# Kernel tuning notes

Hardware: AMD Instinct MI355X
Metric: run time of the kernel (lower is better)

The kernel has to match this reference:

```python
import math
import jax, jax.numpy as jnp
from jax import lax

D_MODEL = 1024
BATCH = 8
SEQ = 2048
DEPTH = 2
DEC_BATCH = 128
DEC_SEQ = 1
PAST_LEN = 16384

N_EVEN = (DEPTH + 1) // 2
N_ODD = DEPTH // 2
RMS_EPS = 1e-6
NORM_EPS = 1e-5

RET_HEADS = 4
RET_DK = D_MODEL // RET_HEADS // 2
RET_DV = D_MODEL // RET_HEADS
RET_QK_WIDTH = RET_HEADS * RET_DK
RET_V_WIDTH = RET_HEADS * RET_DV
RET_CHUNK = 128
ROPE_BASE = 10000.0

S5_GROUP = 16
S5_WIDTH = D_MODEL
S5_GROUPS = S5_WIDTH // S5_GROUP
S5_STATE = 64
S5_DT_MIN = 1e-3
S5_DT_MAX = 1e-1

HG_HEAD_DIM = 128
HG_WIDTH = D_MODEL
HG_HEADS = HG_WIDTH // HG_HEAD_DIM
HG_CHUNK = 64

MIX0_WIDTH = RET_V_WIDTH + S5_WIDTH
IN0_WIDTH = 2 * RET_QK_WIDTH + 2 * RET_V_WIDTH + 2 * S5_WIDTH
SPLIT0 = (RET_QK_WIDTH, 2 * RET_QK_WIDTH, 2 * RET_QK_WIDTH + RET_V_WIDTH,
          2 * RET_QK_WIDTH + 2 * RET_V_WIDTH, 2 * RET_QK_WIDTH + 2 * RET_V_WIDTH + S5_WIDTH)
IN1_WIDTH = 4 * HG_WIDTH


def rms_norm(x, w):
    x32 = x.astype(jnp.float32)
    y = x32 * lax.rsqrt(jnp.mean(x32 * x32, axis=-1, keepdims=True) + RMS_EPS)
    return y.astype(x.dtype) * w


def head_group_norm(o, w):
    mu = jnp.mean(o, axis=-1, keepdims=True)
    c = o - mu
    y = c * lax.rsqrt(jnp.mean(c * c, axis=-1, keepdims=True) + NORM_EPS)
    return y.reshape(o.shape[0], o.shape[1], -1) * w.astype(jnp.float32)


def head_rms_norm(o, w):
    y = o * lax.rsqrt(jnp.mean(o * o, axis=-1, keepdims=True) + RMS_EPS)
    return y.reshape(o.shape[0], o.shape[1], -1) * w.astype(jnp.float32)


def rotary(x, pos):
    half = x.shape[-1] // 2
    inv = ROPE_BASE ** (-jnp.arange(half, dtype=jnp.float32) / half)
    ang = pos.astype(jnp.float32)[:, None] * inv[None, :]
    cos = jnp.cos(ang)[None, :, None, :]
    sin = jnp.sin(ang)[None, :, None, :]
    x1, x2 = x[..., :half], x[..., half:]
    return jnp.concatenate([x1 * cos - x2 * sin, x1 * sin + x2 * cos], axis=-1)


def retention(q, k, v, s0):
    bsz, t, nh, _ = q.shape
    dv = v.shape[-1]
    blk = math.gcd(t, RET_CHUNK)
    nblk = t // blk
    log_gamma = jnp.log1p(-jnp.exp2(-5.0 - jnp.arange(nh, dtype=jnp.float32)))
    idx = jnp.arange(blk, dtype=jnp.float32)
    diff = idx[:, None] - idx[None, :]
    decay_mask = jnp.where(diff >= 0, jnp.exp(log_gamma[:, None, None] * jnp.maximum(diff, 0.0)), 0.0)
    q_decay = jnp.exp(log_gamma[:, None] * (idx + 1.0))[:, :, None]
    k_decay = jnp.exp(log_gamma[:, None] * (blk - 1.0 - idx))[:, :, None]
    blk_decay = jnp.exp(log_gamma * blk)[:, None, None]

    def to_blocks(a):
        return a.reshape(bsz, nblk, blk, nh, a.shape[-1]).transpose(1, 0, 3, 2, 4)

    def step(s, inp):
        qb, kb, vb = inp
        scores = jnp.einsum('bhld,bhmd->bhlm', qb, kb) * decay_mask
        o = (jnp.einsum('bhlm,bhme->bhle', scores, vb)
             + jnp.einsum('bhld,bhde->bhle', qb * q_decay, s))
        s = blk_decay * s + jnp.einsum('bhld,bhle->bhde', kb * k_decay, vb)
        return s, o

    s, o = lax.scan(step, s0, (to_blocks(q), to_blocks(k), to_blocks(v)))
    o = o.transpose(1, 0, 3, 2, 4).reshape(bsz, t, nh, dv)
    return o, s


def s5_scan(u, lam_re, lam_im, log_dt, b_re, b_im, c_re, c_im, d_skip, s0_re, s0_im):
    bsz, t, w = u.shape
    f32 = jnp.float32
    lam_re = lam_re.astype(f32); lam_im = lam_im.astype(f32)
    b_re = b_re.astype(f32); b_im = b_im.astype(f32)
    c_re = c_re.astype(f32); c_im = c_im.astype(f32)
    ug = u.reshape(bsz, t, S5_GROUPS, S5_GROUP).transpose(1, 0, 2, 3)
    dt = jnp.exp(log_dt.astype(f32))[:, None]
    mag = jnp.exp(lam_re * dt)
    ang = lam_im * dt
    lb_re = mag * jnp.cos(ang)
    lb_im = mag * jnp.sin(ang)
    nr = lb_re - 1.0
    den = lam_re * lam_re + lam_im * lam_im
    fac_re = (nr * lam_re + lb_im * lam_im) / den
    fac_im = (lb_im * lam_re - nr * lam_im) / den
    bb_re = fac_re[..., None] * b_re - fac_im[..., None] * b_im
    bb_im = fac_re[..., None] * b_im + fac_im[..., None] * b_re
    x_re = jnp.einsum('tbgc,gpc->tbgp', ug, bb_re)
    x_im = jnp.einsum('tbgc,gpc->tbgp', ug, bb_im)
    s0_re = s0_re.astype(f32); s0_im = s0_im.astype(f32)
    x_re = x_re.at[0].add(lb_re * s0_re - lb_im * s0_im)
    x_im = x_im.at[0].add(lb_re * s0_im + lb_im * s0_re)
    a_re = jnp.broadcast_to(lb_re, (t, 1, S5_GROUPS, S5_STATE))
    a_im = jnp.broadcast_to(lb_im, (t, 1, S5_GROUPS, S5_STATE))

    def combine(e1, e2):
        a1r, a1i, b1r, b1i = e1
        a2r, a2i, b2r, b2i = e2
        return (a2r * a1r - a2i * a1i, a2r * a1i + a2i * a1r,
                a2r * b1r - a2i * b1i + b2r, a2r * b1i + a2i * b1r + b2i)

    _, _, h_re, h_im = lax.associative_scan(combine, (a_re, a_im, x_re, x_im), axis=0)
    y = jnp.einsum('tbgp,gcp->tbgc', h_re, c_re) - jnp.einsum('tbgp,gcp->tbgc', h_im, c_im)
    y = y.transpose(1, 0, 2, 3).reshape(bsz, t, w) + d_skip.astype(f32) * u
    return y, h_re[-1], h_im[-1]


def hgrn2_chunkwise(q, log_f, k, i, s0):
    bsz, t, nh, dk = q.shape
    blk = math.gcd(t, HG_CHUNK)
    nblk = t // blk
    causal = jnp.tril(jnp.ones((blk, blk), dtype=bool))[:, :, None]

    def to_blocks(a):
        return a.reshape(bsz, nblk, blk, nh, a.shape[-1]).transpose(1, 0, 3, 2, 4)

    def step(s, inp):
        qb, fb, kb, ib = inp
        cum = jnp.cumsum(fb, axis=2)
        rel = cum[:, :, :, None, :] - cum[:, :, None, :, :]
        wdec = jnp.exp(jnp.where(causal, rel, -jnp.inf))
        att = jnp.einsum('bhld,bhlmd,bhmd->bhlm', qb, wdec, kb)
        o = (jnp.einsum('bhlm,bhme->bhle', att, ib)
             + jnp.einsum('bhld,bhde->bhle', qb * jnp.exp(cum), s))
        last = cum[:, :, -1:, :]
        s = (jnp.exp(last[:, :, 0, :])[..., None] * s
             + jnp.einsum('bhld,bhle->bhde', kb * jnp.exp(last - cum), ib))
        return s, o

    s, o = lax.scan(step, s0, (to_blocks(q), to_blocks(log_f), to_blocks(k), to_blocks(i)))
    o = o.transpose(1, 0, 3, 2, 4).reshape(bsz, t, nh, dk)
    return o, s


def hgrn_lower_bound(p, layer):
    sm = jax.nn.softmax(p.astype(jnp.float32), axis=0)
    return (jnp.cumsum(sm, axis=0) - sm[0])[layer]


def even_mixer(h, pos, s_ret, s5_re0, s5_im0, w_in, gn_w, lam_re, lam_im, log_dt,
               b_re, b_im, c_re, c_im, d_skip, glu_w, glu_b, w_out):
    bsz, t, _ = h.shape
    f32 = jnp.float32
    z = h @ w_in
    q, k, v, g_a, u, g_b = jnp.split(z, SPLIT0, axis=-1)
    q = rotary(q.astype(f32).reshape(bsz, t, RET_HEADS, RET_DK), pos)
    k = rotary(k.astype(f32).reshape(bsz, t, RET_HEADS, RET_DK), pos) * (RET_DK ** -0.5)
    v = v.astype(f32).reshape(bsz, t, RET_HEADS, RET_DV)
    o_ret, s_ret_new = retention(q, k, v, s_ret.astype(f32))
    a_out = head_group_norm(o_ret, gn_w).astype(h.dtype) * jax.nn.silu(g_a)
    y5, s5_re_new, s5_im_new = s5_scan(u.astype(f32), lam_re, lam_im, log_dt, b_re, b_im,
                                       c_re, c_im, d_skip, s5_re0, s5_im0)
    y5 = jax.nn.gelu(y5).astype(h.dtype)
    y5 = y5 * jax.nn.sigmoid(y5 @ glu_w + glu_b)
    b_out = y5 * jax.nn.silu(g_b)
    out = jnp.concatenate([a_out, b_out], axis=-1) @ w_out
    return out, s_ret_new, s5_re_new, s5_im_new


def odd_mixer(h, s_hg, lower_bound, w_in, norm_w, w_out):
    bsz, t, _ = h.shape
    f32 = jnp.float32
    z = h @ w_in
    q, f_raw, i, g = jnp.split(z, 4, axis=-1)
    q = jax.nn.silu(q.astype(f32))
    f_gate = lower_bound + (1.0 - lower_bound) * jax.nn.sigmoid(f_raw.astype(f32))
    log_f = jnp.log(f_gate)
    k = 1.0 - f_gate
    shp = (bsz, t, HG_HEADS, HG_HEAD_DIM)
    o, s_new = hgrn2_chunkwise(q.reshape(shp), log_f.reshape(shp), k.reshape(shp),
                               i.astype(f32).reshape(shp), s_hg.astype(f32))
    o = head_rms_norm(o, norm_w).astype(h.dtype) * jax.nn.silu(g)
    return o @ w_out, s_new


def trunk(x, pos, ret_s, s5r_s, s5i_s, hg_s, weights):
    (norm_w, final_norm_w, w_in0, ret_gn_w, s5_lam_re, s5_lam_im, s5_log_dt, s5_b_re, s5_b_im,
     s5_c_re, s5_c_im, s5_d, s5_glu_w, s5_glu_b, w_out0, w_in1, hg_lower_bounds, hg_norm_w, w_out1) = weights
    new_ret, new_s5r, new_s5i, new_hg = [], [], [], []
    for layer in range(DEPTH):
        h = rms_norm(x, norm_w[layer])
        if layer % 2 == 0:
            e = layer // 2
            mix, sr, s5r, s5i = even_mixer(h, pos, ret_s[e], s5r_s[e], s5i_s[e], w_in0[e], ret_gn_w[e],
                                           s5_lam_re[e], s5_lam_im[e], s5_log_dt[e], s5_b_re[e], s5_b_im[e],
                                           s5_c_re[e], s5_c_im[e], s5_d[e], s5_glu_w[e], s5_glu_b[e], w_out0[e])
            new_ret.append(sr.astype(x.dtype))
            new_s5r.append(s5r.astype(x.dtype))
            new_s5i.append(s5i.astype(x.dtype))
        else:
            o_idx = layer // 2
            lb = hgrn_lower_bound(hg_lower_bounds, layer)
            mix, sh = odd_mixer(h, hg_s[o_idx], lb, w_in1[o_idx], hg_norm_w[o_idx], w_out1[o_idx])
            new_hg.append(sh.astype(x.dtype))
        x = x + mix
    y = rms_norm(x, final_norm_w)
    return y, jnp.stack(new_ret), jnp.stack(new_s5r), jnp.stack(new_s5i), jnp.stack(new_hg)


def setup_inputs(seed: int = 0) -> dict:
    key = jax.random.key(seed)
    ks = jax.random.split(key, 32)
    f32 = jnp.float32

    def nrm(k, shape, scale):
        return jax.random.normal(k, shape, f32) * scale

    n_idx = jnp.arange(S5_STATE, dtype=f32)
    return {
# ... rest of the reference not shown
```

## Files before the change

### kernel.hip

```cpp
#include <hip/hip_runtime.h>
#include <hip/hip_cooperative_groups.h>
#include <cstdio>
namespace cg = cooperative_groups;

#ifndef PH_MAX
#define PH_MAX 13
#endif
#ifndef COOP
#define COOP 1
#endif

typedef unsigned short bf16_t;
typedef short bf16x8 __attribute__((ext_vector_type(8)));
typedef float f32x4 __attribute__((ext_vector_type(4)));
typedef unsigned u32x4 __attribute__((ext_vector_type(4)));
typedef unsigned u32x2 __attribute__((ext_vector_type(2)));
#define LAS __attribute__((address_space(3)))
#define DEVI __device__ __forceinline__

constexpr int TT = 2048, NBP = 8, MP = 16384, MS = 128, DM = 1024;
constexpr size_t MiB = (size_t)1 << 20;
constexpr size_t O_YP = 0, O_YS = 16777216, O_RETP = 16908288, O_RETS = 17956864, O_S5RP = 34734080, O_S5IP = 34766848,
                 O_S5RS = 34799616, O_S5IS = 35323904, O_HGP = 35848192, O_HGS = 36896768;
constexpr size_t WS_WIN0T = 0, WS_BT1 = 10 * MiB, WS_KT = 18 * MiB, WS_WGLUT = 34 * MiB, WS_WOUT0T = 36 * MiB, WS_WIN1T = 40 * MiB,
// ... 273 lines not shown
        for (int ai = 0; ai < 2; ++ai) {
            if (smp && ai) break;
#pragma unroll
            for (int m = 0; m < 4; ++m) {
                const size_t token = (size_t)u.pm * 256 + ai * 128 + wr * 64 + m * 16 + fr;
                float s = 0.f;
#pragma unroll
                for (int bj = 0; bj < 2; ++bj)
#pragma unroll
                    for (int n = 0; n < 2; ++n) {
                        const int col = u.pn * 256 + bj * 128 + wc * 32 + n * 16 + fq * 4;
                        const f32x4 v = acc[ai][bj][m][n] + *(const f32x4*)(res + token * 1024 + col);
                        *(f32x4*)(dst + token * 1024 + col) = v;
                        if (l0) *(u32x2*)(dstb + token * 1024 + col) = pack4(v);
                        s += v[0] * v[0] + v[1] * v[1] + v[2] * v[2] + v[3] * v[3];
                    }
                s += __shfl_xor(s, 16); s += __shfl_xor(s, 32);
                if (fq == 0) ssq[((size_t)u.pn * MP + token) * 4 + wc] = s;
            }
        }
    } else if (kind == K_Q1 || kind == K_F || kind == K_G1) {
        const float* ssq = (const float*)(ws + WS_SSQ1);
        const float* lb = (const float*)(ws + WS_LB);
#pragma unroll
        for (int ai = 0; ai < 2; ++ai)
#pragma unroll
            for (int m = 0; m < 4; ++m) {
                const size_t token = (size_t)u.pm * 256 + ai * 128 + wr * 64 + m * 16 + fr;
                const float r = row_rstd16(ssq, token);
#pragma unroll
                for (int bj = 0; bj < 2; ++bj)
#pragma unroll
                    for (int n = 0; n < 2; ++n) {
                        const int cl = (u.pn & 3) * 256 + bj * 128 + wc * 32 + n * 16 + fq * 4;
                        f32x4 v = acc[ai][bj][m][n] * r;
                        if (kind == K_F) {
                            const f32x4 l = *(const f32x4*)(lb + cl);
#pragma unroll
                            for (int i = 0; i < 4; ++i) v[i] = __logf(l[i] + (1.f - l[i]) * sigm(v[i]));
                            *(f32x4*)((float*)(ws + WS_CUM) + token * 1024 + cl) = v;
                        } else {
                            v[0] = silu_(v[0]); v[1] = silu_(v[1]); v[2] = silu_(v[2]); v[3] = silu_(v[3]);
                            *(u32x2*)((bf16_t*)(ws + (kind == K_Q1 ? WS_Q1 : WS_SG1)) + token * 1024 + cl) = pack4(v);
                        }
                    }
            }
    } else if (kind == K_SIN1) {
        const float* ssq = (const float*)(ws + WS_SSQ1S);
        const float* lb = (const float*)(ws + WS_LB);
        float* z1 = (float*)(ws + WS_Z1S);
#pragma unroll
        for (int m = 0; m < 4; ++m) {
            const size_t row = wr * 64 + m * 16 + fr;
            const float r = row_rstd16(ssq, row);
            const int ty = u.pn >> 2;
#pragma unroll
            for (int bj = 0; bj < 2; ++bj)
#pragma unroll
                for (int n = 0; n < 2; ++n) {
                    const int cl = (u.pn & 3) * 256 + bj * 128 + wc * 32 + n * 16 + fq * 4;
                    f32x4 v = acc[0][bj][m][n] * r;
                    if (ty == 1) { const f32x4 l = *(const f32x4*)(lb + cl);
#pragma unroll
                        for (int i = 0; i < 4; ++i) v[i] = l[i] + (1.f - l[i]) * sigm(v[i]); }
                    else if (ty != 2) { v[0] = silu_(v[0]); v[1] = silu_(v[1]); v[2] = silu_(v[2]); v[3] = silu_(v[3]); }
                    *(f32x4*)(z1 + row * 4096 + ty * 1024 + cl) = v;
                }
        }
    }
}

DEVI void gemm_phase(const int TIDX, LAS unsigned char* lds, const int K, const int lda, const int ldb, const bool ga, const Sched S, const Params& P) {
    const int tid = TIDX, wid = __builtin_amdgcn_readfirstlane(tid >> 6), lane = tid & 63, wr = wid >> 2, wc = wid & 3, fr = lane & 15, fq = lane >> 4;
    const int nt = K / BK;
    unsigned voffA[2], voffB[2];
#pragma unroll
    for (int i = 0; i < 2; ++i) { int R, C; stage_rc(tid * 16 + i * 8192, R, C); voffA[i] = ga ? (unsigned)(R * 32 + (C >> 4) * (MP * 32) + (C & 15) * 2) : (unsigned)(R * lda + C) * 2u; voffB[i] = (unsigned)(R * ldb + C) * 2u; }
    const size_t kstep = (size_t)(BK * 2), kstepA = ga ? (size_t)4 * MP * 32 : kstep;
    const size_t hstepA = ga ? (size_t)HALF * 32 : (size_t)HALF * lda * 2, hstepB = (size_t)HALF * ldb * 2;
    const unsigned ldsw = (unsigned)wid * 1024u;
    const int aoff = lds_byte(wr * 64 + fr, fq * 8), boff = lds_byte(wc * 32 + fr, fq * 8);
#define PG8_SA(b, h) (((b) * 2 + (h)) * HTB)
#define PG8_SB(b, h) ((4 + (b) * 2 + (h)) * HTB)
#define PG8_STAGE(bufoff, gbase, voff) do { _Pragma("unroll") for (int _i = 0; _i < 2; ++_i) \
        __builtin_amdgcn_global_load_lds((const unsigned*)((const char*)(gbase) + (voff)[_i]), (LAS unsigned*)(lds + (bufoff) + ldsw + _i * 8192), 16, 0, 0); } while (0)
#define PG8_LDA(dst, b, h) do { _Pragma("unroll") for (int m = 0; m < 4; ++m) _Pragma("unroll") for (int k = 0; k < 2; ++k) dst[m][k] = *(const LAS bf16x8*)(lds + PG8_SA(b, h) + aoff + m * 2048 + k * 1024); } while (0)
#define PG8_LDB(dst, b, h) do { _Pragma("unroll") for (int n = 0; n < 2; ++n) _Pragma("unroll") for (int k = 0; k < 2; ++k) dst[n][k] = *(const LAS bf16x8*)(lds + PG8_SB(b, h) + boff + n * 2048 + k * 1024); } while (0)
#define PG8_MMA(ai, bj, At, Bt) do { __builtin_amdgcn_s_setprio(1); _Pragma("unroll") for (int m = 0; m < 4; ++m) _Pragma("unroll") for (int n = 0; n < 2; ++n) _Pragma("unroll") for (int k = 0; k < 2; ++k) \
        acc[ai][bj][m][n] = __builtin_amdgcn_mfma_f32_16x16x32_bf16(Bt[n][k], At[m][k], acc[ai][bj][m][n], 0, 0, 0); __builtin_amdgcn_s_setprio(0); } while (0)
#define PG8_WAIT_V(n) asm volatile("s_waitcnt vmcnt(" #n ")" ::: "memory")
#define PG8_WAIT_L(n) asm volatile("s_waitcnt lgkmcnt(" #n ")" ::: "memory")
#define PG8_BAR __builtin_amdgcn_s_barrier()
#define PG8_SCHED __builtin_amdgcn_sched_barrier(0)
    Unit cur, nxt; int ui = 0;
    if (!S.next(0, cur)) return;
    f32x4 acc[2][2][4][2];
#pragma unroll
    for (int a = 0; a < 2; ++a)
#pragma unroll
        for (int b = 0; b < 2; ++b)
#pragma unroll
            for (int m = 0; m < 4; ++m)
#pragma unroll
                for (int n = 0; n < 2; ++n) acc[a][b][m][n] = (f32x4){0.f, 0.f, 0.f, 0.f};
    bf16x8 At[4][2], B0[2][2], B1[2][2];
    const char* cA = cur.a; const char* cB = cur.b;
    PG8_STAGE(PG8_SB(0, 0), cB, voffB); PG8_STAGE(PG8_SA(0, 0), cA, voffA); PG8_STAGE(PG8_SB(0, 1), cB + hstepB, voffB); PG8_STAGE(PG8_SA(0, 1), cA + hstepA, voffA);
    if (wr == 1) PG8_BAR;
    PG8_WAIT_V(4); PG8_BAR;
    PG8_STAGE(PG8_SB(1, 0), cB + kstep, voffB); PG8_STAGE(PG8_SA(1, 0), cA + kstepA, voffA); PG8_STAGE(PG8_SB(1, 1), cB + hstepB + kstep, voffB);
    PG8_WAIT_V(6); PG8_BAR;
    for (;;) {
        const bool has_next = S.next(ui + 1, nxt);
        const char* nA = has_next ? nxt.a : cA; const char* nB = has_next ? nxt.b : cB;
        for (int t = 0; t < nt; t += 2) {
            const bool last = (t == nt - 2);
            const char* a1 = cA + (size_t)(t + 1) * kstepA;
            const char* a2 = last ? nA : cA + (size_t)(t + 2) * kstepA; const char* b2 = last ? nB : cB + (size_t)(t + 2) * kstep;
            const char* a3 = a2 + kstepA; const char* b3 = b2 + kstep;
            PG8_LDB(B0, 0, 0); PG8_SCHED; PG8_LDA(At, 0, 0); PG8_STAGE(PG8_SA(1, 1), a1 + hstepA, voffA);
            PG8_WAIT_L(8); PG8_BAR; PG8_WAIT_L(0); PG8_MMA(0, 0, At, B0); PG8_BAR; PG8_SCHED;
            PG8_LDB(B1, 0, 1); PG8_STAGE(PG8_SB(0, 0), b2, voffB);
            PG8_BAR; PG8_WAIT_L(0); PG8_MMA(0, 1, At, B1); PG8_BAR;
            PG8_LDA(At, 0, 1); PG8_STAGE(PG8_SA(0, 0), a2, voffA);
            PG8_BAR; PG8_WAIT_L(0); PG8_MMA(1, 0, At, B0); PG8_BAR; PG8_SCHED;
            PG8_STAGE(PG8_SB(0, 1), b2 + hstepB, voffB);
            PG8_WAIT_V(6); PG8_BAR; PG8_MMA(1, 1, At, B1); PG8_BAR;
            PG8_LDB(B0, 1, 0); PG8_SCHED; PG8_LDA(At, 1, 0); PG8_STAGE(PG8_SA(0, 1), a2 + hstepA, voffA);
            PG8_WAIT_L(8); PG8_BAR; PG8_WAIT_L(0); PG8_MMA(0, 0, At, B0); PG8_BAR; PG8_SCHED;
            PG8_LDB(B1, 1, 1); PG8_STAGE(PG8_SB(1, 0), b3, voffB);
            PG8_BAR; PG8_WAIT_L(0); PG8_MMA(0, 1, At, B1); PG8_BAR;
            PG8_LDA(At, 1, 1); PG8_STAGE(PG8_SA(1, 0), a3, voffA);
            PG8_BAR; PG8_WAIT_L(0); PG8_MMA(1, 0, At, B0); PG8_BAR; PG8_SCHED;
            PG8_STAGE(PG8_SB(1, 1), b3 + hstepB, voffB);
            PG8_WAIT_V(6); PG8_BAR; PG8_MMA(1, 1, At, B1); PG8_BAR;
        }
        { int ozv; asm volatile("v_mov_b32 %0, 0" : "=v"(ozv)); epilogue(P, acc, cur, wr, wc, fr + ozv, fq + ozv); }
        if (!has_next) break;
#pragma unroll
        for (int a = 0; a < 2; ++a)
#pragma unroll
            for (int b = 0; b < 2; ++b)
#pragma unroll
                for (int m = 0; m < 4; ++m)
#pragma unroll
                    for (int n = 0; n < 2; ++n) acc[a][b][m][n] = (f32x4){0.f, 0.f, 0.f, 0.f};
        cur = nxt; cA = nA; cB = nB; ++ui;
    }
    PG8_WAIT_V(0);
    if (wr == 0) PG8_BAR;
    PG8_BAR;
}

DEVI void prep_transpose(const int TIDX, const int BIDX, float* tile  , const float* src, int K, int N, bf16_t* dst, const float* kscale, bool permqk, int job0, int& jobbase, int gsz) {
    const int ntk = K / 64, ntn = N / 64, njobs = ntk * ntn, tid = TIDX;
    for (int jb = job0 - jobbase; jb < njobs; jb += gsz) {
        if (jb < 0) continue;
        const int tn = jb / ntk, tk = jb % ntk, n0 = tn * 64, k0 = tk * 64;
        int c0 = n0;
        if (permqk && n0 < 1024) { const int tile_ = n0 >> 8, cp = n0 & 255, bj = cp >> 7, w = cp & 127; c0 = tile_ * 256 + (w >> 6) * 128 + bj * 64; }
        __syncthreads();
#pragma unroll
        for (int s = 0; s < 2; ++s) {
            const int r = (tid >> 4) + 32 * s, c4 = (tid & 15) * 4;
            f32x4 v = *(const f32x4*)(src + (size_t)(k0 + r) * N + c0 + c4);
            const float sc = kscale ? kscale[k0 + r] : 1.f;
            tile[r * 65 + c4] = v[0] * sc; tile[r * 65 + c4 + 1] = v[1] * sc; tile[r * 65 + c4 + 2] = v[2] * sc; tile[r * 65 + c4 + 3] = v[3] * sc;
        }
        __syncthreads();
        const int n = tid >> 3, k8 = (tid & 7) * 8;
        u32x4 o;
        o.x = pack2(tile[(k8 + 0) * 65 + n], tile[(k8 + 1) * 65 + n]); o.y = pack2(tile[(k8 + 2) * 65 + n], tile[(k8 + 3) * 65 + n]);
        o.z = pack2(tile[(k8 + 4) * 65 + n], tile[(k8 + 5) * 65 + n]); o.w = pack2(tile[(k8 + 6) * 65 + n], tile[(k8 + 7) * 65 + n]);
        *(u32x4*)(dst + (size_t)(n0 + n) * K + k0 + k8) = o;
    }
    jobbase += njobs;
}

DEVI void prep_s5_tables(const int TIDX, const int BIDX, float* L, const Params& p, int g) {
    float* pwr = L;
    float* pwi = pwr + 17 * 64;
    float* bbr = pwi + 17 * 64;
    float* bbi = bbr + 1024;
    float* cr = bbi + 1024;
    float* ci = cr + 1024;
    float* kg = ci + 1024;
    const int tid = TIDX;
    char* ws = p.ws;
    __syncthreads();
    if (tid < 64) {
        const int pp = tid;
        const double dt = exp((double)p.logdt[g]);
        const double lr = p.lamre[g * 64 + pp], li = p.lamim[g * 64 + pp];
        for (int t = 0; t <= 16; ++t) {
            const double mag = exp(lr * dt * t), ang = li * dt * t;
            pwr[t * 64 + pp] = (float)(mag * cos(ang)); pwi[t * 64 + pp] = (float)(mag * sin(ang));
        }
        const double mag = exp(lr * dt), ang = li * dt, lbr = mag * cos(ang), lbi = mag * sin(ang);
        const double nr = lbr - 1.0, den = lr * lr + li * li, fr = (nr * lr + lbi * li) / den, fi = (lbi * lr - nr * li) / den;
        float* lam1 = (float*)(ws + WS_LAM1); float* lam16 = (float*)(ws + WS_LAM16); float* bbg = (float*)(ws + WS_BBG);
        lam1[(g * 64 + pp) * 2] = (float)lbr; lam1[(g * 64 + pp) * 2 + 1] = (float)lbi;
        lam16[(g * 64 + pp) * 2] = pwr[16 * 64 + pp]; lam16[(g * 64 + pp) * 2 + 1] = pwi[16 * 64 + pp];
        for (int c = 0; c < 16; ++c) {
            const double br = p.bre[(g * 64 + pp) * 16 + c], bi = p.bim[(g * 64 + pp) * 16 + c];
            const float xr = (float)(fr * br - fi * bi), xi = (float)(fr * bi + fi * br);
            bbr[pp * 16 + c] = xr; bbi[pp * 16 + c] = xi;
            bbg[((g * 64 + pp) * 16 + c) * 2] = xr; bbg[((g * 64 + pp) * 16 + c) * 2 + 1] = xi;
        }
    }
    for (int i = tid; i < 1024; i += 512) { cr[i] = p.cre[g * 1024 + i]; ci[i] = p.cim[g * 1024 + i]; }
    __syncthreads();
    for (int i = tid; i < 4096; i += 512) {
        const int tau = i >> 8, c = (i >> 4) & 15, cp = i & 15;
        float s = 0.f;
        for (int pp = 0; pp < 64; ++pp) {
            const float a = pwr[tau * 64 + pp], b = pwi[tau * 64 + pp], xr = bbr[pp * 16 + cp], xi = bbi[pp * 16 + cp];
            s += cr[c * 64 + pp] * (a * xr - b * xi) - ci[c * 64 + pp] * (a * xi + b * xr);
        }
        kg[i] = s;
    }
    __syncthreads();
    bf16_t* bt2 = (bf16_t*)(ws + WS_BT2) + (size_t)g * 256 * 384;
    for (int i = tid; i < 256 * 48; i += 512) {
        const int n = i / 48, k8 = (i % 48) * 8, t = n >> 4, c = n & 15;
        float v[8];
#pragma unroll
        for (int j = 0; j < 8; ++j) {
            const int k = k8 + j;
            if (k < 256) { const int s = k >> 4, cp = k & 15; v[j] = t >= s ? kg[(t - s) * 256 + c * 16 + cp] : 0.f; }
            else { const int q = k - 256, pp = q & 63; const float a = pwr[(t + 1) * 64 + pp], b = pwi[(t + 1) * 64 + pp];
                v[j] = q < 64 ? (cr[c * 64 + pp] * a - ci[c * 64 + pp] * b) : -(cr[c * 64 + pp] * b + ci[c * 64 + pp] * a); }
        }
        u32x4 o; o.x = pack2(v[0], v[1]); o.y = pack2(v[2], v[3]); o.z = pack2(v[4], v[5]); o.w = pack2(v[6], v[7]);
        *(u32x4*)(bt2 + (size_t)n * 384 + k8) = o;
    }
    bf16_t* bt1 = (bf16_t*)(ws + WS_BT1) + (size_t)g * 256 * 256;
    for (int i = tid; i < 256 * 32; i += 512) {
        const int n = i >> 5, k8 = (i & 31) * 8;
        float v[8];
#pragma unroll
        for (int j = 0; j < 8; ++j) {
            const int k = k8 + j, s = k >> 4, cp = k & 15;
            if (n >= 128) v[j] = 0.f;
            else { const int pp = n & 63; const float a = pwr[(15 - s) * 64 + pp], b = pwi[(15 - s) * 64 + pp], xr = bbr[pp * 16 + cp], xi = bbi[pp * 16 + cp];
                v[j] = n < 64 ? (a * xr - b * xi) : (a * xi + b * xr); }
        }
        u32x4 o; o.x = pack2(v[0], v[1]); o.y = pack2(v[2], v[3]); o.z = pack2(v[4], v[5]); o.w = pack2(v[6], v[7]);
        *(u32x4*)(bt1 + (size_t)n * 256 + k8) = o;
    }
}

DEVI void phase_prep(const int TIDX, const int BIDX, float* L, const Params& p) {
    const int tid = TIDX, bid = BIDX, G = gridDim.x, lane = tid & 63, wid = tid >> 6;
    char* ws = p.ws;
    for (int g = G - 1 - bid; g < 64; g += G) if (g >= 0) prep_s5_tables(TIDX, BIDX, L, p, g);
    __syncthreads();
    int jobbase = 0;
    prep_transpose(TIDX, BIDX, L, p.win0, 1024, 5120, (bf16_t*)(ws + WS_WIN0T), nullptr, true, bid, jobbase, G);
    prep_transpose(TIDX, BIDX, L, p.gluw, 1024, 1024, (bf16_t*)(ws + WS_WGLUT), nullptr, false, bid, jobbase, G);
    prep_transpose(TIDX, BIDX, L, p.wout0, 2048, 1024, (bf16_t*)(ws + WS_WOUT0T), nullptr, false, bid, jobbase, G);
    prep_transpose(TIDX, BIDX, L, p.win1, 1024, 4096, (bf16_t*)(ws + WS_WIN1T), p.normw + 1024, false, bid, jobbase, G);
    prep_transpose(TIDX, BIDX, L, p.wout1, 1024, 1024, (bf16_t*)(ws + WS_WOUT1T), nullptr, false, bid, jobbase, G);
    bf16_t* h0 = (bf16_t*)(p.out + O_RETS); bf16_t* h0s = (bf16_t*)(ws + WS_H0S);
    for (int row = bid * 8 + wid; row < MP + 256; row += G * 8) {
        bf16_t* d = row < MP ? h0 + (size_t)row * 1024 : h0s + (size_t)(row - MP) * 1024;
        if (row >= MP + MS) { for (int i = 0; i < 4; ++i) *(u32x2*)(d + i * 256 + lane * 4) = (u32x2){0u, 0u}; continue; }
        const float* x = row < MP ? p.xp + (size_t)row * 1024 : p.xs + (size_t)(row - MP) * 1024;
        f32x4 v[4]; float s = 0.f;
#pragma unroll
        for (int i = 0; i < 4; ++i) { v[i] = *(const f32x4*)(x + i * 256 + lane * 4); s += v[i][0] * v[i][0] + v[i][1] * v[i][1] + v[i][2] * v[i][2] + v[i][3] * v[i][3]; }
        s = wave_sum(s);
        const float r = rsqrtf(s * (1.0f / 1024.0f) + 1e-6f);
#pragma unroll
        for (int i = 0; i < 4; ++i) { const f32x4 w = *(const f32x4*)(p.normw + i * 256 + lane * 4); *(u32x2*)(d + i * 256 + lane * 4) = pack4(v[i] * r * w); }
    }
    for (int i = bid * 512 + tid; i < 128 * 1024 / 8; i += G * 512) {
        const u32x4 z = {0u, 0u, 0u, 0u};
        *(u32x4*)((bf16_t*)(ws + WS_Y5S) + 128 * 1024 + (size_t)i * 8) = z;
        *(u32x4*)((bf16_t*)(ws + WS_X1SB) + 128 * 1024 + (size_t)i * 8) = z;
        *(u32x4*)((bf16_t*)(ws + WS_O1S) + 128 * 1024 + (size_t)i * 8) = z;
        *(u32x4*)((bf16_t*)(ws + WS_MIX0S) + 128 * 2048 + (size_t)i * 16) = z;
        *(u32x4*)((bf16_t*)(ws + WS_MIX0S) + 128 * 2048 + (size_t)i * 16 + 8) = z;
    }
    float* rope = (float*)(ws + WS_ROPE);
    for (int i = bid * 512 + tid; i < 2049 * 64; i += G * 512) {
        const int pr = i >> 6, j = i & 63; const double pos = pr == 2048 ? 16384.0 : (double)pr;
        const double inv = exp2(-(double)j * (13.287712379549449 / 64.0));
        const double rev = pos * inv * 0.15915494309189535; const double fr = rev - floor(rev); const double a = fr * 6.283185307179586;
        rope[pr * 128 + j] = (float)cos(a); rope[pr * 128 + 64 + j] = (float)sin(a);
    }
    float* lb = (float*)(ws + WS_LB);
    for (int i = bid * 512 + tid; i < 1024; i += G * 512) lb[i] = 1.f / (1.f + expf(p.hglb[i] - p.hglb[1024 + i]));
}

DEVI float ret_lg(int h) { return log1pf(-exp2f(-5.0f - (float)h)); }

DEVI void phase_R1(const int TIDX, const int BIDX, bf16_t* L, const Params& p) {
    const int tid = TIDX, wid = tid >> 6, lane = tid & 63, r16 = lane & 15, g = lane >> 4;
    const bf16_t* kt = (const bf16_t*)(p.ws + WS_KT); const bf16_t* vt = (const bf16_t*)(p.ws + WS_VT);
    float* kvt = p.out + O_YP;
    for (int it = BIDX; it < 512; it += gridDim.x) {
        const int bh = it >> 4, c = it & 15, h = bh & 3, t0 = c * 128; const float lg = ret_lg(h);
        __syncthreads();
        { const int d = tid >> 2, seg = tid & 3;
#pragma unroll
          for (int q = 0; q < 4; ++q) {
              const int l0 = seg * 32 + q * 8;
              const u32x4 v = *(const u32x4*)(kt + ((size_t)bh * 128 + d) * 2048 + t0 + l0);
              u32x4 o; const unsigned* vv = (const unsigned*)&v; unsigned* oo = (unsigned*)&o;
#pragma unroll
              for (int j = 0; j < 4; ++j) oo[j] = pack2(bflo(vv[j]) * __expf(lg * (float)(127 - l0 - 2 * j)), bfhi(vv[j]) * __expf(lg * (float)(126 - l0 - 2 * j)));
              *(u32x4*)(L + d * 136 + l0) = o; } }
        __syncthreads();
        bf16x8 bfr[2][4];
#pragma unroll
        for (int ct = 0; ct < 2; ++ct)
#pragma unroll
            for (int kk = 0; kk < 4; ++kk) bfr[ct][kk] = *(const bf16x8*)(vt + ((size_t)bh * 256 + wid * 32 + ct * 16 + r16) * 2048 + t0 + kk * 32 + g * 8);
#pragma unroll
        for (int rt = 0; rt < 8; ++rt) {
            f32x4 a0 = {0.f, 0.f, 0.f, 0.f}, a1 = a0;
#pragma unroll
            for (int kk = 0; kk < 4; ++kk) { const bf16x8 a = *(const bf16x8*)(L + (rt * 16 + r16) * 136 + kk * 32 + g * 8); a0 = mfma16(a, bfr[0][kk], a0); a1 = mfma16(a, bfr[1][kk], a1); }
            float* d0 = kvt + (((size_t)bh * 16 + c) * 256 + wid * 32 + r16) * 128 + rt * 16 + g * 4;
            *(f32x4*)d0 = a0; *(f32x4*)(d0 + 16 * 128) = a1;
        }
    }
}

DEVI void phase_R2(const int TIDX, const int BIDX, const Params& p) {
    float* kvt = p.out + O_YP;
    for (int i = BIDX * 512 + TIDX; i < 32 * 256 * 16; i += gridDim.x * 512) {
        const int q = i & 15, e = (i >> 4) & 255, bh = i >> 12, h = bh & 3; const float dec = __expf(ret_lg(h) * 128.f);
        f32x4 s0 = {0.f, 0.f, 0.f, 0.f}, s1 = s0;
#pragma unroll 4
        for (int c = 0; c < 16; ++c) {
            float* ptr = kvt + (((size_t)bh * 16 + c) * 256 + e) * 128 + q * 8;
            const f32x4 v0 = *(const f32x4*)ptr, v1 = *(const f32x4*)(ptr + 4);
            u32x4 o; o.x = pack2(s0[0], s0[1]); o.y = pack2(s0[2], s0[3]); o.z = pack2(s1[0], s1[1]); o.w = pack2(s1[2], s1[3]);
            *(u32x4*)ptr = o;
            s0 = s0 * dec + v0; s1 = s1 * dec + v1;
        }
        float* o = p.out + O_RETP + ((size_t)bh * 128 + q * 8) * 256 + e;
#pragma unroll
        for (int j = 0; j < 4; ++j) { o[(size_t)j * 256] = s0[j]; o[(size_t)(j + 4) * 256] = s1[j]; }
    }
}

DEVI void phase_R3(const int TIDX, const int BIDX, bf16_t* L, const Params& p) {
    const int tid = TIDX, wid = tid >> 6, lane = tid & 63, r16 = lane & 15, g = lane >> 4;
    const bf16_t* Q = (const bf16_t*)(p.ws + WS_Q); const bf16_t* KN = (const bf16_t*)(p.ws + WS_KN); const bf16_t* vt = (const bf16_t*)(p.ws + WS_VT);
    const bf16_t* sga = (const bf16_t*)(p.ws + WS_SGA); bf16_t* mix = (bf16_t*)(p.out + O_HGS);
    const float* kvt = p.out + O_YP;
    bf16_t* strip = L + wid * 16 * 136;
    for (int it = BIDX; it < 512; it += gridDim.x) {
        const int bh = it >> 4, c = it & 15, h = bh & 3, b = bh >> 2, l0 = wid * 16; const size_t tok0 = (size_t)b * 2048 + c * 128; const float lg = ret_lg(h);
        bf16x8 qa[4];
#pragma unroll
        for (int kk = 0; kk < 4; ++kk) qa[kk] = *(const bf16x8*)(Q + (tok0 + l0 + r16) * 512 + h * 128 + kk * 32 + g * 8);
        __syncthreads();
        for (int j = 0; j < 8; ++j) {
            f32x4 s = {0.f, 0.f, 0.f, 0.f};
            if (j <= wid) {
#pragma unroll
                for (int kk = 0; kk < 4; ++kk) s = mfma16(qa[kk], *(const bf16x8*)(KN + (tok0 + j * 16 + r16) * 512 + h * 128 + kk * 32 + g * 8), s);
            }
#pragma unroll
            for (int r = 0; r < 4; ++r) {
                const int li = l0 + g * 4 + r, mi = j * 16 + r16; const float v = (j <= wid && li >= mi) ? s[r] * __expf(lg * (float)(li - mi)) : 0.f;
                strip[(g * 4 + r) * 136 + mi] = f2bf(v);
            }
        }
        f32x4 acc[16];
#pragma unroll
        for (int jt = 0; jt < 16; ++jt) acc[jt] = (f32x4){0.f, 0.f, 0.f, 0.f};
        if (c > 0) {
            const float* sb = kvt + ((size_t)bh * 16 + c) * 256 * 128;
#pragma unroll
            for (int jt = 0; jt < 16; ++jt)
#pragma unroll
                for (int kk = 0; kk < 4; ++kk) acc[jt] = mfma16(qa[kk], *(const bf16x8*)(sb + (size_t)(jt * 16 + r16) * 128 + kk * 32 + g * 8), acc[jt]);
            float qd[4];
#pragma unroll
            for (int r = 0; r < 4; ++r) qd[r] = __expf(lg * (float)(l0 + g * 4 + r + 1));
#pragma unroll
            for (int jt = 0; jt < 16; ++jt)
#pragma unroll
                for (int r = 0; r < 4; ++r) acc[jt][r] *= qd[r];
        }
        __syncthreads();
        for (int kk = 0; kk <= (wid >> 1); ++kk) {
            const bf16x8 a = *(const bf16x8*)(strip + r16 * 136 + kk * 32 + g * 8);
#pragma unroll
            for (int jt = 0; jt < 16; ++jt) acc[jt] = mfma16(a, *(const bf16x8*)(vt + ((size_t)bh * 256 + jt * 16 + r16) * 2048 + c * 128 + kk * 32 + g * 8), acc[jt]);
        }
        float mu[4], rs[4];
#pragma unroll
        for (int r = 0; r < 4; ++r) {
            float s = 0.f;
#pragma unroll
            for (int jt = 0; jt < 16; ++jt) s += acc[jt][r];
            s = grp16_sum(s); mu[r] = s * (1.f / 256.f);
            float q = 0.f;
#pragma unroll
            for (int jt = 0; jt < 16; ++jt) { const float d = acc[jt][r] - mu[r]; q += d * d; }
            q = grp16_sum(q); rs[r] = rsqrtf(q * (1.f / 256.f) + 1e-5f);
        }
#pragma unroll
        for (int jt = 0; jt < 16; ++jt) {
            const int e = jt * 16 + r16; const float gw = p.gnw[h * 256 + e];
#pragma unroll
            for (int r = 0; r < 4; ++r) {
                const size_t token = tok0 + l0 + g * 4 + r;
                const float v = (acc[jt][r] - mu[r]) * rs[r] * gw * bf2f(sga[token * 1024 + h * 256 + e]);
                mix[token * 2048 + h * 256 + e] = f2bf(v);
// ... 347 lines not shown
```

Measured before the change: 2.062 ms.

## Parallelize S5 table prep and use barrier-free per-wave weight transposes

The weight transpose now has each wave read eight K-rows directly and write packed bf16 columns, so the shared-memory tile and its two barriers per job are gone. The S5 table prep now spreads its double-precision power and B-bar computations over all threads instead of a single wave. Blocks that do the S5 tables are kept out of the transpose job split, so the two kinds of prep work run side by side. Global reads in the transpose become 64-float row segments per wave, less contiguous per thread than the old f32x4 loads, and lambda terms are recomputed once per channel.

```diff
diff --git a/kernel.hip b/kernel.hip
--- a/kernel.hip
+++ b/kernel.hip
@@ -449,27 +449,19 @@
     PG8_BAR;
 }
 
-DEVI void prep_transpose(const int TIDX, const int BIDX, float* tile  , const float* src, int K, int N, bf16_t* dst, const float* kscale, bool permqk, int job0, int& jobbase, int gsz) {
-    const int ntk = K / 64, ntn = N / 64, njobs = ntk * ntn, tid = TIDX;
+DEVI void prep_transpose(const int TIDX, const int BIDX, float* tile, const float* src, int K, int N, bf16_t* dst, const float* kscale, bool permqk, int job0, int& jobbase, int gsz) {
+    (void)tile;
+    const int nk8 = K / 8, ntn = N / 64, njobs = ntn * (nk8 / 8), lane = TIDX & 63, wid = TIDX >> 6;
     for (int jb = job0 - jobbase; jb < njobs; jb += gsz) {
         if (jb < 0) continue;
-        const int tn = jb / ntk, tk = jb % ntk, n0 = tn * 64, k0 = tk * 64;
+        const int tn = jb / (nk8 / 8), tk = jb % (nk8 / 8), n0 = tn * 64, k0 = tk * 64 + wid * 8;
         int c0 = n0;
         if (permqk && n0 < 1024) { const int tile_ = n0 >> 8, cp = n0 & 255, bj = cp >> 7, w = cp & 127; c0 = tile_ * 256 + (w >> 6) * 128 + bj * 64; }
-        __syncthreads();
-#pragma unroll
-        for (int s = 0; s < 2; ++s) {
-            const int r = (tid >> 4) + 32 * s, c4 = (tid & 15) * 4;
-            f32x4 v = *(const f32x4*)(src + (size_t)(k0 + r) * N + c0 + c4);
-            const float sc = kscale ? kscale[k0 + r] : 1.f;
-            tile[r * 65 + c4] = v[0] * sc; tile[r * 65 + c4 + 1] = v[1] * sc; tile[r * 65 + c4 + 2] = v[2] * sc; tile[r * 65 + c4 + 3] = v[3] * sc;
-        }
-        __syncthreads();
-        const int n = tid >> 3, k8 = (tid & 7) * 8;
-        u32x4 o;
-        o.x = pack2(tile[(k8 + 0) * 65 + n], tile[(k8 + 1) * 65 + n]); o.y = pack2(tile[(k8 + 2) * 65 + n], tile[(k8 + 3) * 65 + n]);
-        o.z = pack2(tile[(k8 + 4) * 65 + n], tile[(k8 + 5) * 65 + n]); o.w = pack2(tile[(k8 + 6) * 65 + n], tile[(k8 + 7) * 65 + n]);
-        *(u32x4*)(dst + (size_t)(n0 + n) * K + k0 + k8) = o;
+        float v[8];
+#pragma unroll
+        for (int j = 0; j < 8; ++j) v[j] = src[(size_t)(k0 + j) * N + c0 + lane] * (kscale ? kscale[k0 + j] : 1.f);
+        u32x4 o; o.x = pack2(v[0], v[1]); o.y = pack2(v[2], v[3]); o.z = pack2(v[4], v[5]); o.w = pack2(v[6], v[7]);
+        *(u32x4*)(dst + (size_t)(n0 + lane) * K + k0) = o;
     }
     jobbase += njobs;
 }
@@ -485,26 +477,28 @@
     const int tid = TIDX;
     char* ws = p.ws;
     __syncthreads();
-    if (tid < 64) {
-        const int pp = tid;
+    {
         const double dt = exp((double)p.logdt[g]);
-        const double lr = p.lamre[g * 64 + pp], li = p.lamim[g * 64 + pp];
-        for (int t = 0; t <= 16; ++t) {
+        for (int i = tid; i < 17 * 64; i += 512) {
+            const int t = i >> 6, pp = i & 63;
+            const double lr = p.lamre[g * 64 + pp], li = p.lamim[g * 64 + pp];
             const double mag = exp(lr * dt * t), ang = li * dt * t;
             pwr[t * 64 + pp] = (float)(mag * cos(ang)); pwi[t * 64 + pp] = (float)(mag * sin(ang));
         }
-        const double mag = exp(lr * dt), ang = li * dt, lbr = mag * cos(ang), lbi = mag * sin(ang);
-        const double nr = lbr - 1.0, den = lr * lr + li * li, fr = (nr * lr + lbi * li) / den, fi = (lbi * lr - nr * li) / den;
-        float* lam1 = (float*)(ws + WS_LAM1); float* lam16 = (float*)(ws + WS_LAM16); float* bbg = (float*)(ws + WS_BBG);
-        lam1[(g * 64 + pp) * 2] = (float)lbr; lam1[(g * 64 + pp) * 2 + 1] = (float)lbi;
-        lam16[(g * 64 + pp) * 2] = pwr[16 * 64 + pp]; lam16[(g * 64 + pp) * 2 + 1] = pwi[16 * 64 + pp];
-        for (int c = 0; c < 16; ++c) {
+        for (int i = tid; i < 1024; i += 512) {
+            const int pp = i >> 4, c = i & 15;
+            const double lr = p.lamre[g * 64 + pp], li = p.lamim[g * 64 + pp];
+            const double mag = exp(lr * dt), ang = li * dt, lbr = mag * cos(ang), lbi = mag * sin(ang);
+            const double nr = lbr - 1.0, den = lr * lr + li * li, fr = (nr * lr + lbi * li) / den, fi = (lbi * lr - nr * li) / den;
             const double br = p.bre[(g * 64 + pp) * 16 + c], bi = p.bim[(g * 64 + pp) * 16 + c];
             const float xr = (float)(fr * br - fi * bi), xi = (float)(fr * bi + fi * br);
-            bbr[pp * 16 + c] = xr; bbi[pp * 16 + c] = xi;
-            bbg[((g * 64 + pp) * 16 + c) * 2] = xr; bbg[((g * 64 + pp) * 16 + c) * 2 + 1] = xi;
-        }
-    }
+            bbr[i] = xr; bbi[i] = xi;
+            float* bbg = (float*)(ws + WS_BBG); bbg[(g * 1024 + i) * 2] = xr; bbg[(g * 1024 + i) * 2 + 1] = xi;
+            if (c == 0) { float* lam1 = (float*)(ws + WS_LAM1); lam1[(g * 64 + pp) * 2] = (float)lbr; lam1[(g * 64 + pp) * 2 + 1] = (float)lbi; }
+        }
+    }
+    __syncthreads();
+    if (tid < 64) { float* lam16 = (float*)(ws + WS_LAM16); lam16[(g * 64 + tid) * 2] = pwr[16 * 64 + tid]; lam16[(g * 64 + tid) * 2 + 1] = pwi[16 * 64 + tid]; }
     for (int i = tid; i < 1024; i += 512) { cr[i] = p.cre[g * 1024 + i]; ci[i] = p.cim[g * 1024 + i]; }
     __syncthreads();
     for (int i = tid; i < 4096; i += 512) {
@@ -552,12 +546,14 @@
     char* ws = p.ws;
     for (int g = G - 1 - bid; g < 64; g += G) if (g >= 0) prep_s5_tables(TIDX, BIDX, L, p, g);
     __syncthreads();
+    const int GT = G > 64 ? G - 64 : G;
+    const int tb = (G > 64 && bid >= GT) ? (1 << 28) : bid;
     int jobbase = 0;
-    prep_transpose(TIDX, BIDX, L, p.win0, 1024, 5120, (bf16_t*)(ws + WS_WIN0T), nullptr, true, bid, jobbase, G);
-    prep_transpose(TIDX, BIDX, L, p.gluw, 1024, 1024, (bf16_t*)(ws + WS_WGLUT), nullptr, false, bid, jobbase, G);
-    prep_transpose(TIDX, BIDX, L, p.wout0, 2048, 1024, (bf16_t*)(ws + WS_WOUT0T), nullptr, false, bid, jobbase, G);
-    prep_transpose(TIDX, BIDX, L, p.win1, 1024, 4096, (bf16_t*)(ws + WS_WIN1T), p.normw + 1024, false, bid, jobbase, G);
-    prep_transpose(TIDX, BIDX, L, p.wout1, 1024, 1024, (bf16_t*)(ws + WS_WOUT1T), nullptr, false, bid, jobbase, G);
+    prep_transpose(TIDX, BIDX, L, p.win0, 1024, 5120, (bf16_t*)(ws + WS_WIN0T), nullptr, true, tb, jobbase, GT);
+    prep_transpose(TIDX, BIDX, L, p.gluw, 1024, 1024, (bf16_t*)(ws + WS_WGLUT), nullptr, false, tb, jobbase, GT);
+    prep_transpose(TIDX, BIDX, L, p.wout0, 2048, 1024, (bf16_t*)(ws + WS_WOUT0T), nullptr, false, tb, jobbase, GT);
+    prep_transpose(TIDX, BIDX, L, p.win1, 1024, 4096, (bf16_t*)(ws + WS_WIN1T), p.normw + 1024, false, tb, jobbase, GT);
+    prep_transpose(TIDX, BIDX, L, p.wout1, 1024, 1024, (bf16_t*)(ws + WS_WOUT1T), nullptr, false, tb, jobbase, GT);
     bf16_t* h0 = (bf16_t*)(p.out + O_RETS); bf16_t* h0s = (bf16_t*)(ws + WS_H0S);
     for (int row = bid * 8 + wid; row < MP + 256; row += G * 8) {
         bf16_t* d = row < MP ? h0 + (size_t)row * 1024 : h0s + (size_t)(row - MP) * 1024;
```

Result: faster. 2.017 ms (-2.2%).
